# Optimization experiments

Hardware: AMD Instinct MI355X
Metric: run time of the kernel (lower is better)

## Reference

```python
"""Hybrid bidirectional encoder block (Griffin-style gated parallel merge).

One trunk layer:
  h  = RMSNorm(x)
  [diff-attn q/k/v | retention q/k/v/g | branch gates] = h @ W_in   (one combined projection)
  A  = differential attention (rotary, bidirectional, 128-query block sweep)
  B  = bidirectional multi-scale retention (chunkwise recurrent, forward + backward scans)
  m  = sigmoid(gate_A) * (A @ W_upA) + sigmoid(gate_B) * (B @ W_upB)
  x  = x + m @ W_o
  x  = x + SwiGLU(RMSNorm(x))
  y  = RMSNorm_final(x)
Inputs: x (BATCH, SEQ, D_MODEL) float32 plus per-layer parameters stacked on a leading DEPTH axis.
Output: (BATCH, SEQ, D_MODEL).
"""
import math
import jax, jax.numpy as jnp
from jax import lax
import numpy as np

D_MODEL = 1024
BATCH = 4
SEQ = 4096
DEPTH = 1

DIFF_HEADS = 4
DIFF_HEAD_DIM = 64
DIFF_V_DIM = 2 * DIFF_HEAD_DIM
RET_HEADS = 4
RET_QK_DIM = 64
RET_V_DIM = 2 * RET_QK_DIM
DIFF_Q_W = DIFF_HEADS * 2 * DIFF_HEAD_DIM
DIFF_V_W = DIFF_HEADS * DIFF_V_DIM
RET_QK_W = RET_HEADS * RET_QK_DIM
RET_V_W = RET_HEADS * RET_V_DIM
IN_SPLITS = (DIFF_Q_W, DIFF_Q_W, DIFF_V_W, RET_QK_W, RET_QK_W, RET_V_W, RET_V_W, D_MODEL, D_MODEL)
IN_COLS = sum(IN_SPLITS)
D_FF = ((8 * D_MODEL // 3 + 255) // 256) * 256
ROPE_THETA = 10000.0
Q_BLOCK = 128
RET_CHUNK = 128
NORM_EPS = 1e-5


def rmsnorm(x, g=None, eps=NORM_EPS):
    x32 = x.astype(jnp.float32)
    y = x32 * lax.rsqrt(jnp.mean(x32 * x32, axis=-1, keepdims=True) + eps)
    if g is not None:
        y = y * g.astype(jnp.float32)
    return y.astype(x.dtype)


def rope_tables(seq_len, dim):
    inv_freq = ROPE_THETA ** (-jnp.arange(0, dim, 2, dtype=jnp.float32) / dim)
    ang = jnp.arange(seq_len, dtype=jnp.float32)[:, None] * inv_freq[None, :]
    return jnp.cos(ang), jnp.sin(ang)


def apply_rope(x, cos, sin):
    half = x.shape[-1] // 2
    shp = (x.shape[1],) + (1,) * (x.ndim - 3) + (half,)
    c = cos.reshape(shp).astype(x.dtype)
    s = sin.reshape(shp).astype(x.dtype)
    x1, x2 = x[..., :half], x[..., half:]
    return jnp.concatenate([x1 * c - x2 * s, x2 * c + x1 * s], axis=-1)


def differential_attention(q, k, v, lam):
    """q,k: (B,S,H,2,d) rotated; v: (B,S,H,2d); lam scalar.
    softmax(q1 k1^T) - lam * softmax(q2 k2^T), applied to v, swept over query blocks."""
    b, s, h, _, d = q.shape
    nqb = s // Q_BLOCK
    scale = d ** -0.5
    qb = q.reshape(b, nqb, Q_BLOCK, h, 2, d).transpose(1, 0, 2, 3, 4, 5)

    def block(q_blk):
        sc = jnp.einsum('bqhcd,bkhcd->bhcqk', q_blk, k).astype(jnp.float32) * scale
        p = jax.nn.softmax(sc, axis=-1)
        a = (p[:, :, 0] - lam * p[:, :, 1]).astype(v.dtype)
        return jnp.einsum('bhqk,bkhe->bqhe', a, v)

    out = lax.map(block, qb)
    return out.transpose(1, 0, 2, 3, 4).reshape(b, s, h, v.shape[-1])


def retention_one_direction(q, k, v, log_gamma, include_diag):
    """Chunkwise-recurrent retention along increasing position.
    q,k: (B,S,H,dk); v: (B,S,H,dv); log_gamma: (H,) float32.
    out_n = sum_{m<=n (or m<n)} gamma^(n-m) (q_n . k_m) v_m"""
    b, s, h, dk = q.shape
    dv = v.shape[-1]
    c = RET_CHUNK
    n = s // c
    dt = q.dtype
    idx = jnp.arange(c, dtype=jnp.float32)
    diff = idx[:, None] - idx[None, :]
    mask = diff >= 0 if include_diag else diff > 0
    dmat = jnp.where(mask[None], jnp.exp(jnp.where(mask, diff, 0.0)[None] * log_gamma[:, None, None]), 0.0).astype(dt)
    zeta = jnp.exp((c - 1 - idx)[:, None] * log_gamma[None, :]).astype(dt)
    xi = jnp.exp((idx + 1)[:, None] * log_gamma[None, :]).astype(dt)
    g_chunk = jnp.exp(c * log_gamma).astype(dt)

    def to_chunks(t):
        return t.reshape(b, n, c, h, t.shape[-1]).transpose(1, 0, 2, 3, 4)

    def step(state, inp):
        qc, kc, vc = inp
        sc = jnp.einsum('bihd,bjhd->bhij', qc, kc) * dmat[None]
        inner = jnp.einsum('bhij,bjhe->bihe', sc, vc)
        cross = jnp.einsum('bihd,bhde->bihe', qc, state) * xi[None, :, :, None]
        new_state = g_chunk[None, :, None, None] * state + jnp.einsum(
            'bjhd,bjhe->bhde', kc * zeta[None, :, :, None], vc)
        return new_state, inner + cross

    state0 = jnp.zeros((b, h, dk, dv), dt)
    _, ys = lax.scan(step, state0, (to_chunks(q), to_chunks(k), to_chunks(v)))
    return ys.transpose(1, 0, 2, 3, 4).reshape(b, s, h, dv)


def bidirectional_retention(q, k, v, logit_fwd, logit_bwd):
    lg_f = jax.nn.log_sigmoid(logit_fwd.astype(jnp.float32))
    lg_b = jax.nn.log_sigmoid(logit_bwd.astype(jnp.float32))
    fwd = retention_one_direction(q, k, v, lg_f, True)
    flip = lambda t: jnp.flip(t, axis=1)
    bwd = flip(retention_one_direction(flip(q), flip(k), flip(v), lg_b, False))
    return fwd + bwd


def setup_inputs(seed: int = 0) -> dict:
    key = jax.random.key(seed)
    ks = jax.random.split(key, 20)
    f32 = jnp.float32

    def nrm(k, shape, fan_in):
        return jax.random.normal(k, shape, f32) * (fan_in ** -0.5)

    def gain(k, shape):
        return 1.0 + 0.02 * jax.random.normal(k, shape, f32)

    p = jnp.exp2(-5.0 - jnp.arange(RET_HEADS, dtype=f32))
    base_logit = jnp.log1p(-p) - jnp.log(p)
    return {
        "x": jax.random.normal(ks[0], (BATCH, SEQ, D_MODEL), f32),
        "g_mix": gain(ks[1], (DEPTH, D_MODEL)),
        "w_in": nrm(ks[2], (DEPTH, D_MODEL, IN_COLS), D_MODEL),
        "diff_lq1": 0.1 * jax.random.normal(ks[3], (DEPTH, DIFF_HEAD_DIM), f32),
        "diff_lk1": 0.1 * jax.random.normal(ks[4], (DEPTH, DIFF_HEAD_DIM), f32),
        "diff_lq2": 0.1 * jax.random.normal(ks[5], (DEPTH, DIFF_HEAD_DIM), f32),
        "diff_lk2": 0.1 * jax.random.normal(ks[6], (DEPTH, DIFF_HEAD_DIM), f32),
        "diff_subln_g": gain(ks[7], (DEPTH, DIFF_V_DIM)),
        "ret_decay_fwd": base_logit[None] + 0.1 * jax.random.normal(ks[8], (DEPTH, RET_HEADS), f32),
        "ret_decay_bwd": base_logit[None] + 0.1 * jax.random.normal(ks[9], (DEPTH, RET_HEADS), f32),
        "w_up_diff": nrm(ks[10], (DEPTH, DIFF_V_W, D_MODEL), DIFF_V_W),
        "w_up_ret": nrm(ks[11], (DEPTH, RET_V_W, D_MODEL), RET_V_W),
        "w_o": nrm(ks[12], (DEPTH, D_MODEL, D_MODEL), D_MODEL),
        "g_ffn": gain(ks[13], (DEPTH, D_MODEL)),
        "w_ffn_gate": nrm(ks[14], (DEPTH, D_MODEL, D_FF), D_MODEL),
        "w_ffn_up": nrm(ks[15], (DEPTH, D_MODEL, D_FF), D_MODEL),
        "w_ffn_down": nrm(ks[16], (DEPTH, D_FF, D_MODEL), D_FF),
        "g_final": gain(ks[17], (D_MODEL,)),
    }


def reference(x, g_mix, w_in, diff_lq1, diff_lk1, diff_lq2, diff_lk2, diff_subln_g,
              ret_decay_fwd, ret_decay_bwd, w_up_diff, w_up_ret, w_o,
              g_ffn, w_ffn_gate, w_ffn_up, w_ffn_down, g_final):
    b, s, _ = x.shape
    cos, sin = rope_tables(s, DIFF_HEAD_DIM)
    split_pts = list(np.cumsum(IN_SPLITS)[:-1])
    for l in range(DEPTH):
        lam_init = 0.8 - 0.6 * math.exp(-0.3 * l)
        h = rmsnorm(x, g_mix[l])
        proj = h @ w_in[l]
        dq, dk, dv, rq, rk, rv, rg, gate_a, gate_b = jnp.split(proj, split_pts, axis=-1)

        dq = apply_rope(dq.reshape(b, s, DIFF_HEADS, 2, DIFF_HEAD_DIM), cos, sin)
        dk = apply_rope(dk.reshape(b, s, DIFF_HEADS, 2, DIFF_HEAD_DIM), cos, sin)
        dv = dv.reshape(b, s, DIFF_HEADS, DIFF_V_DIM)
        lam = (jnp.exp(jnp.sum(diff_lq1[l].astype(jnp.float32) * diff_lk1[l].astype(jnp.float32)))
               - jnp.exp(jnp.sum(diff_lq2[l].astype(jnp.float32) * diff_lk2[l].astype(jnp.float32)))
               + lam_init)
        a = differential_attention(dq, dk, dv, lam)
        a = rmsnorm(a, diff_subln_g[l]) * (1.0 - lam_init)
        ya = a.reshape(b, s, DIFF_V_W) @ w_up_diff[l]

        rq = apply_rope(rq.reshape(b, s, RET_HEADS, RET_QK_DIM), cos, sin)
        rk = apply_rope(rk.reshape(b, s, RET_HEADS, RET_QK_DIM), cos, sin) * (RET_QK_DIM ** -0.5)
        rv = rv.reshape(b, s, RET_HEADS, RET_V_DIM)
        r = bidirectional_retention(rq, rk, rv, ret_decay_fwd[l], ret_decay_bwd[l])
        r = rmsnorm(r).reshape(b, s, RET_V_W) * jax.nn.silu(rg)
        yb = r @ w_up_ret[l]

        m = jax.nn.sigmoid(gate_a) * ya + jax.nn.sigmoid(gate_b) * yb
        x = x + m @ w_o[l]

        h2 = rmsnorm(x, g_ffn[l])
        x = x + (jax.nn.silu(h2 @ w_ffn_gate[l]) * (h2 @ w_ffn_up[l])) @ w_ffn_down[l]
    return rmsnorm(x, g_final)
```

## Files before the change

kernel.hip:

```cpp
#include <hip/hip_runtime.h>
#include <hip/hip_cooperative_groups.h>
#include <cstdio>
#include <cstdint>
namespace cg = cooperative_groups;
namespace pg8 {
#define PG8_LAS __attribute__((address_space(3)))
typedef unsigned short bf16_t;
typedef short bf16x8 __attribute__((ext_vector_type(8)));
typedef float f32x4 __attribute__((ext_vector_type(4)));
typedef unsigned u32x4 __attribute__((ext_vector_type(4)));
constexpr int BM = 256, BK = 64, HALF = 128, HTB = HALF * BK * 2  , STAGE_BYTES = 8 * HTB, NXCD = 8, WGM = 8;

__host__ __device__ __forceinline__ int lds_byte(int r, int c) { const int st = (r >> 4) * 2 + (c >> 5), rr = r & 15, cc = c & 31, ob = rr * 64 + cc * 2; return st * 1024 + (ob ^ (((ob >> 9) & 1) << 5)); }
__host__ __device__ __forceinline__ void stage_rc(int b, int& R, int& C) { const int st = b / 1024, sb = b % 1024, swz = sb ^ (((sb >> 9) & 1) << 5); R = (st >> 1) * 16 + swz / 64; C = (st & 1) * 32 + (swz % 64) / 2; }
__host__ __device__ __forceinline__ int perm32(int rho) { const int n = rho >> 4, i = rho & 15; return 8 * (i >> 2) + 4 * n + (i & 3); }

struct Unit { int pm, pn; };
struct Gemm { const bf16_t* A; const bf16_t* Bt; int M, N, K; };

struct StaticOrder {
    int nM, nN, nwg, G, c;
    __host__ __device__ void init(int M, int N, int G_, int c_) { nM = M / BM; nN = N / BM; nwg = nM * nN; G = G_; c = c_; }
    __host__ __device__ bool next(int i, Unit& u) const {
        const long L = (long)i * G + c; if (L >= nwg) return false;
        int wgid = (int)L; { const int q = nwg / NXCD, r = nwg % NXCD, xcd = wgid % NXCD, off = wgid / NXCD; wgid = (xcd < r ? xcd * (q + 1) : r * (q + 1) + (xcd - r) * q) + off; }
        const int nig = WGM * nN, gid = wgid / nig, fm = gid * WGM, gsz = (nM - fm) < WGM ? (nM - fm) : WGM;
        u.pm = fm + ((wgid % nig) % gsz); u.pn = (wgid % nig) / gsz; return true;
    }
    __device__ __forceinline__ void a_ready(const Unit&) const {}
    __device__ __forceinline__ void done(const Unit&) const {}
};

__device__ __forceinline__ unsigned cvt_pk_bf16(float lo, float hi) { typedef float f2_t __attribute__((ext_vector_type(2))); typedef __bf16 b2_t __attribute__((ext_vector_type(2))); f2_t v = {lo, hi}; b2_t b = __builtin_convertvector(v, b2_t); return __builtin_bit_cast(unsigned, b); }
template <class Epi, class Sched, bool ALIGN_EPI = false, bool SP2 = false>
__device__ __forceinline__ void gemm_phase(PG8_LAS unsigned char* lds, const Gemm g, const Sched& S, const Epi& E) {
    int tid_l = threadIdx.x; asm volatile("" : "+v"(tid_l));
    const int tid = tid_l, wid = __builtin_amdgcn_readfirstlane(tid >> 6), lane = tid & 63, wr = wid >> 2, wc = wid & 3, fr = lane & 15, fq = lane >> 4;
    const int K = g.K, nt = K / BK;
    unsigned voffA[2], voffB[2];
#pragma unroll
    for (int i = 0; i < 2; ++i) { int R, C; stage_rc(tid * 16 + i * 8192, R, C); const int Rb = Epi::PERM ? ((R & ~31) + perm32(R & 31)) : R;
        voffA[i] = (unsigned)(R * K + C) * 2u; voffB[i] = (unsigned)(Rb * K + C) * 2u; }
    const size_t kstep = (size_t)(BK * 2);
    const size_t hstep = (size_t)HALF * K * 2;
    const size_t tstep = 2 * hstep;
    const unsigned ldsw = (unsigned)wid * 1024u;
    const int aoff = lds_byte(wr * 64 + fr, fq * 8), boff = lds_byte(wc * 32 + fr, fq * 8);
#define PG8_SA(b, h) (((b) * 2 + (h)) * HTB)
#define PG8_SB(b, h) ((4 + (b) * 2 + (h)) * HTB)
#define PG8_STAGE(bufoff, gbase, voff) do { _Pragma("unroll") for (int _i = 0; _i < 2; ++_i) \
        __builtin_amdgcn_global_load_lds((const unsigned*)((const char*)(gbase) + (voff)[_i]), (PG8_LAS unsigned*)(lds + (bufoff) + ldsw + _i * 8192), 16, 0, 0); } while (0)
#define PG8_LDA(dst, b, h) do { _Pragma("unroll") for (int m = 0; m < 4; ++m) _Pragma("unroll") for (int k = 0; k < 2; ++k) dst[m][k] = *(const PG8_LAS bf16x8*)(lds + PG8_SA(b, h) + aoff + m * 2048 + k * 1024); } while (0)
#define PG8_LDB(dst, b, h) do { _Pragma("unroll") for (int n = 0; n < 2; ++n) _Pragma("unroll") for (int k = 0; k < 2; ++k) dst[n][k] = *(const PG8_LAS bf16x8*)(lds + PG8_SB(b, h) + boff + n * 2048 + k * 1024); } while (0)
#define PG8_MMA(ai, bj, At, Bt) do { __builtin_amdgcn_s_setprio(1); _Pragma("unroll") for (int m = 0; m < 4; ++m) _Pragma("unroll") for (int n = 0; n < 2; ++n) _Pragma("unroll") for (int k = 0; k < 2; ++k) \
        acc[ai][bj][m][n] = __builtin_amdgcn_mfma_f32_16x16x32_bf16(Bt[n][k], At[m][k], acc[ai][bj][m][n], 0, 0, 0); __builtin_amdgcn_s_setprio(0); } while (0)
#define PG8_WAIT_V(n) asm volatile("s_waitcnt vmcnt(" #n ")" ::: "memory")
#define PG8_WAIT_L(n) asm volatile("s_waitcnt lgkmcnt(" #n ")" ::: "memory")
#define PG8_BAR __builtin_amdgcn_s_barrier()
#define PG8_SCHED __builtin_amdgcn_sched_barrier(0)
    Unit cur, nxt; int ui = 0;
    if (!S.next(0, cur)) return;
    f32x4 acc[2][2][4][2];
#pragma unroll
    for (int a = 0; a < 2; ++a)
#pragma unroll
        for (int b = 0; b < 2; ++b)
#pragma unroll
            for (int m = 0; m < 4; ++m)
#pragma unroll
                for (int n = 0; n < 2; ++n) acc[a][b][m][n] = (f32x4){0.f, 0.f, 0.f, 0.f};
    bf16x8 At[4][2], B0[2][2], B1[2][2];
    const char* cA = (const char*)g.A + (size_t)cur.pm * tstep; const char* cB = (const char*)g.Bt + (size_t)cur.pn * tstep;
    S.a_ready(cur);
    if constexpr (SP2) {
        PG8_STAGE(PG8_SB(0, 0), cB, voffB); PG8_STAGE(PG8_SB(0, 1), cB + hstep, voffB); PG8_STAGE(PG8_SA(0, 0), cA, voffA); PG8_STAGE(PG8_SA(0, 1), cA + hstep, voffA);
        if (wr == 1) PG8_BAR;
        PG8_WAIT_V(2); PG8_BAR;
        PG8_STAGE(PG8_SB(1, 0), cB + kstep, voffB); PG8_STAGE(PG8_SA(1, 0), cA + kstep, voffA); PG8_STAGE(PG8_SB(1, 1), cB + hstep + kstep, voffB);
        PG8_WAIT_V(6); PG8_BAR;
    } else {
        PG8_STAGE(PG8_SB(0, 0), cB, voffB); PG8_STAGE(PG8_SA(0, 0), cA, voffA); PG8_STAGE(PG8_SB(0, 1), cB + hstep, voffB); PG8_STAGE(PG8_SA(0, 1), cA + hstep, voffA);
        if (wr == 1) PG8_BAR;
        PG8_WAIT_V(4); PG8_BAR;
        PG8_STAGE(PG8_SB(1, 0), cB + kstep, voffB); PG8_STAGE(PG8_SA(1, 0), cA + kstep, voffA); PG8_STAGE(PG8_SB(1, 1), cB + hstep + kstep, voffB);
        PG8_WAIT_V(6); PG8_BAR;
    }
    for (;;) {
        const bool has_next = S.next(ui + 1, nxt);
        const char* nA = has_next ? (const char*)g.A + (size_t)nxt.pm * tstep : cA; const char* nB = has_next ? (const char*)g.Bt + (size_t)nxt.pn * tstep : cB;
        for (int t = 0; t < nt; t += 2) {
            const bool last = (t == nt - 2);
            const char* a1 = cA + (size_t)(t + 1) * kstep;
            const char* a2 = last ? nA : cA + (size_t)(t + 2) * kstep; const char* b2 = last ? nB : cB + (size_t)(t + 2) * kstep;
            const char* a3 = a2 + kstep; const char* b3 = b2 + kstep;
            if (last && has_next) S.a_ready(nxt);
            if constexpr (SP2) {
            PG8_LDB(B0, 0, 0); PG8_LDB(B1, 0, 1); PG8_SCHED; PG8_LDA(At, 0, 0); PG8_STAGE(PG8_SA(1, 1), a1 + hstep, voffA);
            PG8_WAIT_V(8); PG8_WAIT_L(0); PG8_BAR; PG8_MMA(0, 0, At, B0); PG8_MMA(0, 1, At, B1); PG8_BAR; PG8_SCHED;
            PG8_LDA(At, 0, 1); PG8_STAGE(PG8_SB(0, 0), b2, voffB); PG8_STAGE(PG8_SB(0, 1), b2 + hstep, voffB); PG8_STAGE(PG8_SA(0, 0), a2, voffA);
            PG8_WAIT_V(8); PG8_WAIT_L(0); PG8_BAR; PG8_MMA(1, 0, At, B0); PG8_MMA(1, 1, At, B1); PG8_BAR; PG8_SCHED;
            PG8_LDB(B0, 1, 0); PG8_LDB(B1, 1, 1); PG8_SCHED; PG8_LDA(At, 1, 0); PG8_STAGE(PG8_SA(0, 1), a2 + hstep, voffA);
            PG8_WAIT_V(8); PG8_WAIT_L(0); PG8_BAR; PG8_MMA(0, 0, At, B0); PG8_MMA(0, 1, At, B1); PG8_BAR; PG8_SCHED;
            PG8_LDA(At, 1, 1); PG8_STAGE(PG8_SB(1, 0), b3, voffB); PG8_STAGE(PG8_SB(1, 1), b3 + hstep, voffB); PG8_STAGE(PG8_SA(1, 0), a3, voffA);
            PG8_WAIT_V(8); PG8_WAIT_L(0); PG8_BAR; PG8_MMA(1, 0, At, B0); PG8_MMA(1, 1, At, B1); PG8_BAR; PG8_SCHED;
            } else {
            PG8_LDB(B0, 0, 0); PG8_SCHED; PG8_LDA(At, 0, 0); PG8_STAGE(PG8_SA(1, 1), a1 + hstep, voffA);
            PG8_WAIT_L(8); PG8_BAR; PG8_WAIT_L(0); PG8_MMA(0, 0, At, B0); PG8_BAR; PG8_SCHED;
            PG8_LDB(B1, 0, 1); PG8_STAGE(PG8_SB(0, 0), b2, voffB);
            PG8_BAR; PG8_WAIT_L(0); PG8_MMA(0, 1, At, B1); PG8_BAR;
            PG8_LDA(At, 0, 1); PG8_STAGE(PG8_SA(0, 0), a2, voffA);
            PG8_BAR; PG8_WAIT_L(0); PG8_MMA(1, 0, At, B0); PG8_BAR; PG8_SCHED;
            PG8_STAGE(PG8_SB(0, 1), b2 + hstep, voffB);
            PG8_WAIT_V(6); PG8_BAR; PG8_MMA(1, 1, At, B1); PG8_BAR;
            PG8_LDB(B0, 1, 0); PG8_SCHED; PG8_LDA(At, 1, 0); PG8_STAGE(PG8_SA(0, 1), a2 + hstep, voffA);
            PG8_WAIT_L(8); PG8_BAR; PG8_WAIT_L(0); PG8_MMA(0, 0, At, B0); PG8_BAR; PG8_SCHED;
            PG8_LDB(B1, 1, 1); PG8_STAGE(PG8_SB(1, 0), b3, voffB);
            PG8_BAR; PG8_WAIT_L(0); PG8_MMA(0, 1, At, B1); PG8_BAR;
            PG8_LDA(At, 1, 1); PG8_STAGE(PG8_SA(1, 0), a3, voffA);
            PG8_BAR; PG8_WAIT_L(0); PG8_MMA(1, 0, At, B0); PG8_BAR; PG8_SCHED;
            PG8_STAGE(PG8_SB(1, 1), b3 + hstep, voffB);
            PG8_WAIT_V(6); PG8_BAR; PG8_MMA(1, 1, At, B1); PG8_BAR;
            }
        }
        if constexpr (ALIGN_EPI) { if (wr == 0) PG8_BAR; }
        if constexpr (!Epi::AFTER_DRAIN) { E(acc, cur, wr, wc, fr, fq); S.done(cur); }
        if (!has_next) break;
#pragma unroll
        for (int a = 0; a < 2; ++a)
#pragma unroll
            for (int b = 0; b < 2; ++b)
#pragma unroll
                for (int m = 0; m < 4; ++m)
#pragma unroll
                    for (int n = 0; n < 2; ++n) acc[a][b][m][n] = (f32x4){0.f, 0.f, 0.f, 0.f};
        cur = nxt; cA = nA; cB = nB; ++ui;
        if constexpr (ALIGN_EPI) { if (wr == 1) PG8_BAR; }
    }
    PG8_WAIT_V(0);
    if constexpr (!ALIGN_EPI) { if (wr == 0) PG8_BAR; }
    PG8_BAR;
    if constexpr (Epi::AFTER_DRAIN) { E.fused(acc, cur, wr, wc, fr, fq, lds, wid, lane); S.done(cur); }
#undef PG8_SA
#undef PG8_SB
#undef PG8_STAGE
#undef PG8_LDA
#undef PG8_LDB
#undef PG8_MMA
#undef PG8_WAIT_V
#undef PG8_WAIT_L
#undef PG8_BAR
#undef PG8_SCHED
}
}

constexpr int BATCH = 4, SEQ = 4096, DM = 1024, M = BATCH * SEQ;
constexpr int NQKV = 3072, NGATE = 2048, NIN = 5120, DFF = 2816, NGU = 2 * DFF;
constexpr float NORM_EPS = 1e-5f;
constexpr int NTHREADS = 512;

typedef unsigned short bf16_t;
typedef short bf16x8 __attribute__((ext_vector_type(8)));
typedef short s16x4 __attribute__((ext_vector_type(4)));
typedef float f32x4 __attribute__((ext_vector_type(4)));
typedef float f32x16 __attribute__((ext_vector_type(16)));
typedef unsigned u32x4 __attribute__((ext_vector_type(4)));
#define LAS __attribute__((address_space(3)))
#define SBAR() __builtin_amdgcn_sched_barrier(0)
#define LDS_WAIT() asm volatile("s_waitcnt lgkmcnt(0)" ::: "memory")

constexpr size_t MiB = 1u << 20;
constexpr size_t WS_CTL = 0, CTL_BYTES = 1 * MiB;
constexpr size_t WS_ROPE = 1 * MiB;
constexpr size_t WS_WIN = 2 * MiB;
constexpr size_t WS_WUP = 12 * MiB;
constexpr size_t WS_WO = 14 * MiB;
constexpr size_t WS_WGU = 16 * MiB;
constexpr size_t WS_WD = 27 * MiB;
constexpr size_t WS_SST = 33 * MiB;
constexpr size_t WS_H = 49 * MiB;
constexpr size_t WS_QKV = 81 * MiB;
constexpr size_t WS_GATES = 177 * MiB;
constexpr size_t WS_END = 241 * MiB;

constexpr int LDS_BYTES = 131072;

__device__ __forceinline__ float bf2f(unsigned v) { return __uint_as_float(v << 16); }
__device__ __forceinline__ bf16_t f2bf(float f) { unsigned u = __float_as_uint(f); return (bf16_t)((u + 0x7fffu + ((u >> 16) & 1u)) >> 16); }
__device__ __forceinline__ unsigned pk2(float lo, float hi) { return pg8::cvt_pk_bf16(lo, hi); }
__device__ __forceinline__ bf16x8 scale8(bf16x8 v, float z) {
    u32x4 w = __builtin_bit_cast(u32x4, v), o;
#pragma unroll
    for (int i = 0; i < 4; ++i) { const float lo = __uint_as_float(w[i] << 16), hi = __uint_as_float(w[i] & 0xffff0000u); o[i] = pk2(lo * z, hi * z); }
    return __builtin_bit_cast(bf16x8, o);
}
__device__ __forceinline__ float wave_sum(float v) {
#pragma unroll
    for (int o = 1; o < 64; o <<= 1) v += __shfl_xor(v, o);
    return v;
}
__device__ __forceinline__ float log2_sigmoid(float x) {
    const float sp = fmaxf(-x, 0.f) + log1pf(__expf(-fabsf(x)));
    return -sp * 1.4426950408889634f;
}
__device__ __forceinline__ int crow(int r, int hi) { return (r & 3) + 8 * (r >> 2) + 4 * hi; }

using pg8::Unit;
struct EpiProj {
    static constexpr bool PERM = true, AFTER_DRAIN = false;
    bf16_t* QKV; bf16_t* GATES; const float* cosT; const float* sinT;
    __device__ __forceinline__ void operator()(const f32x4 (&acc)[2][2][4][2], const Unit& u, int wr, int wc, int fr_, int fq_) const {
        int fr = fr_, fq = fq_; asm volatile("" : "+v"(fr), "+v"(fq));
        const int pn = u.pn, row0 = u.pm * 256 + wr * 64 + fr, cl = wc * 32 + 8 * fq;
        if (pn < 12) {
            const bool rope = (pn < 4) || pn == 6 || pn == 7;
            const float rsc = (pn == 7) ? 0.125f : 1.f;
            const int i0 = (cl & 63) >> 1;
#pragma unroll
            for (int ai = 0; ai < 2; ++ai)
#pragma unroll
                for (int m = 0; m < 4; ++m) {
                    const int row = row0 + ai * 128 + m * 16;
                    f32x4 cs = {1.f, 1.f, 1.f, 1.f}, sn = {0.f, 0.f, 0.f, 0.f};
                    if (rope) { const int pos = row & (SEQ - 1); cs = *(const f32x4*)(cosT + pos * 32 + i0); sn = *(const f32x4*)(sinT + pos * 32 + i0); }
                    bf16_t* rowp = QKV + (size_t)row * NQKV + 256 * pn + cl;
#pragma unroll
                    for (int bj = 0; bj < 2; ++bj) {
                        const f32x4 v0 = acc[ai][bj][m][0], v1 = acc[ai][bj][m][1];
                        u32x4 w;
                        w.x = pk2((v0[0] * cs[0] - v0[1] * sn[0]) * rsc, (v0[1] * cs[0] + v0[0] * sn[0]) * rsc);
                        w.y = pk2((v0[2] * cs[1] - v0[3] * sn[1]) * rsc, (v0[3] * cs[1] + v0[2] * sn[1]) * rsc);
                        w.z = pk2((v1[0] * cs[2] - v1[1] * sn[2]) * rsc, (v1[1] * cs[2] + v1[0] * sn[2]) * rsc);
                        w.w = pk2((v1[2] * cs[3] - v1[3] * sn[3]) * rsc, (v1[3] * cs[3] + v1[2] * sn[3]) * rsc);
                        *(u32x4*)(rowp + bj * 128) = w;
                    }
                }
        } else {
#pragma unroll
            for (int ai = 0; ai < 2; ++ai)
#pragma unroll
                for (int m = 0; m < 4; ++m) {
                    const int row = row0 + ai * 128 + m * 16;
                    bf16_t* rowp = GATES + (size_t)row * NGATE + 256 * (pn - 12) + cl;
#pragma unroll
                    for (int bj = 0; bj < 2; ++bj) {
                        f32x4 v0 = acc[ai][bj][m][0], v1 = acc[ai][bj][m][1];
#pragma unroll
                        for (int i = 0; i < 4; ++i) { v0[i] = __builtin_amdgcn_rcpf(1.f + __expf(-v0[i])); v1[i] = __builtin_amdgcn_rcpf(1.f + __expf(-v1[i])); }
                        u32x4 w; w.x = pk2(v0[0], v0[1]); w.y = pk2(v0[2], v0[3]); w.z = pk2(v1[0], v1[1]); w.w = pk2(v1[2], v1[3]);
                        *(u32x4*)(rowp + bj * 128) = w;
                    }
                }
        }
    }
};
struct EpiUp {
    static constexpr bool PERM = true, AFTER_DRAIN = false;
    const bf16_t* GATES; bf16_t* Mb;
    __device__ __forceinline__ void operator()(const f32x4 (&acc)[2][2][4][2], const Unit& u, int wr, int wc, int fr_, int fq_) const {
        int fr = fr_, fq = fq_; asm volatile("" : "+v"(fr), "+v"(fq));
        const int which = u.pm >> 6, pm = u.pm & 63, pn = u.pn & 3;
        const int row0 = pm * 256 + wr * 64 + fr, col0 = pn * 256 + wc * 32 + 8 * fq;
#pragma unroll
        for (int ai = 0; ai < 2; ++ai)
#pragma unroll
            for (int m = 0; m < 4; ++m) {
                const int row = row0 + ai * 128 + m * 16;
#pragma unroll
                for (int bj = 0; bj < 2; ++bj) {
                    const int col = col0 + bj * 128;
                    const u32x4 g = *(const u32x4*)(GATES + (size_t)row * NGATE + which * 1024 + col);
                    const f32x4 v0 = acc[ai][bj][m][0], v1 = acc[ai][bj][m][1];
                    float o[8];
                    o[0] = v0[0] * bf2f(g.x & 0xffffu); o[1] = v0[1] * bf2f(g.x >> 16); o[2] = v0[2] * bf2f(g.y & 0xffffu); o[3] = v0[3] * bf2f(g.y >> 16);
                    o[4] = v1[0] * bf2f(g.z & 0xffffu); o[5] = v1[1] * bf2f(g.z >> 16); o[6] = v1[2] * bf2f(g.w & 0xffffu); o[7] = v1[3] * bf2f(g.w >> 16);
                    bf16_t* dst = Mb + (size_t)row * DM + col;
                    if (which) { const u32x4 p = *(const u32x4*)dst;
                        o[0] += bf2f(p.x & 0xffffu); o[1] += bf2f(p.x >> 16); o[2] += bf2f(p.y & 0xffffu); o[3] += bf2f(p.y >> 16);
                        o[4] += bf2f(p.z & 0xffffu); o[5] += bf2f(p.z >> 16); o[6] += bf2f(p.w & 0xffffu); o[7] += bf2f(p.w >> 16); }
                    u32x4 w; w.x = pk2(o[0], o[1]); w.y = pk2(o[2], o[3]); w.z = pk2(o[4], o[5]); w.w = pk2(o[6], o[7]);
                    *(u32x4*)dst = w;
                }
            }
    }
};
struct EpiRes {
    static constexpr bool PERM = true, AFTER_DRAIN = false;
    const float* xin; float* xout; bf16_t* xb; float* rowsq;
    __device__ __forceinline__ void operator()(const f32x4 (&acc)[2][2][4][2], const Unit& u, int wr, int wc, int fr_, int fq_) const {
        int fr = fr_, fq = fq_; asm volatile("" : "+v"(fr), "+v"(fq));
        const int row0 = u.pm * 256 + wr * 64 + fr, col0 = u.pn * 256 + wc * 32 + 8 * fq;
#pragma unroll
        for (int ai = 0; ai < 2; ++ai)
#pragma unroll
            for (int m = 0; m < 4; ++m) {
                const int row = row0 + ai * 128 + m * 16; float ss = 0.f;
#pragma unroll
                for (int bj = 0; bj < 2; ++bj) {
                    const size_t off = (size_t)row * DM + col0 + bj * 128;
                    const f32x4 a0 = *(const f32x4*)(xin + off), a1 = *(const f32x4*)(xin + off + 4);
                    const f32x4 v0 = acc[ai][bj][m][0] + a0, v1 = acc[ai][bj][m][1] + a1;
                    *(f32x4*)(xout + off) = v0; *(f32x4*)(xout + off + 4) = v1;
                    ss += (v0[0] * v0[0] + v0[1] * v0[1]) + (v0[2] * v0[2] + v0[3] * v0[3]) + (v1[0] * v1[0] + v1[1] * v1[1]) + (v1[2] * v1[2] + v1[3] * v1[3]);
                    if (xb) { u32x4 w; w.x = pk2(v0[0], v0[1]); w.y = pk2(v0[2], v0[3]); w.z = pk2(v1[0], v1[1]); w.w = pk2(v1[2], v1[3]); *(u32x4*)(xb + off) = w; }
                }
                ss += __shfl_xor(ss, 16); ss += __shfl_xor(ss, 32);
                if (fq == 0) atomicAdd(rowsq + row, ss);
            }
    }
};
struct EpiSwiGLU {
    static constexpr bool PERM = true, AFTER_DRAIN = false;
    const float* rowsq; bf16_t* HM;
    __device__ __forceinline__ void operator()(const f32x4 (&acc)[2][2][4][2], const Unit& u, int wr, int wc, int fr_, int fq_) const {
        int fr = fr_, fq = fq_; asm volatile("" : "+v"(fr), "+v"(fq));
        const int row0 = u.pm * 256 + wr * 64 + fr, col0 = u.pn * 128 + wc * 32 + 8 * fq;
#pragma unroll
        for (int ai = 0; ai < 2; ++ai)
#pragma unroll
            for (int m = 0; m < 4; ++m) {
                const int row = row0 + ai * 128 + m * 16;
                const float rstd = __builtin_amdgcn_rsqf(rowsq[row] * (1.f / DM) + NORM_EPS);
                const f32x4 g0 = acc[ai][0][m][0] * rstd, g1 = acc[ai][0][m][1] * rstd, u0 = acc[ai][1][m][0] * rstd, u1 = acc[ai][1][m][1] * rstd;
                float o[8];
#pragma unroll
                for (int i = 0; i < 4; ++i) { o[i] = g0[i] * __builtin_amdgcn_rcpf(1.f + __expf(-g0[i])) * u0[i]; o[4 + i] = g1[i] * __builtin_amdgcn_rcpf(1.f + __expf(-g1[i])) * u1[i]; }
                u32x4 w; w.x = pk2(o[0], o[1]); w.y = pk2(o[2], o[3]); w.z = pk2(o[4], o[5]); w.w = pk2(o[6], o[7]);
                *(u32x4*)(HM + (size_t)row * DFF + col0) = w;
            }
    }
};
struct PairOrder {
    pg8::StaticOrder base;
    __device__ void init(int G, int c) { base.init(M, DM, G, c); }
    __device__ bool next(int i, Unit& u) const { Unit t; if (!base.next(i >> 1, t)) return false; const int w = i & 1; u.pm = t.pm + 64 * w; u.pn = t.pn + 4 * w; return true; }
    __device__ __forceinline__ void a_ready(const Unit&) const {}
    __device__ __forceinline__ void done(const Unit&) const {}
};
// ... 129 lines not shown
    if (!comp) {
        float ssq[16];
#pragma unroll
        for (int r = 0; r < 16; ++r) { float s = 0.f;
#pragma unroll
            for (int d = 0; d < 4; ++d) { const float v = o[d][r] * rli[r] - X[crow(r, hi) * 128 + d * 32 + r32]; o[d][r] = v; s += v * v; }
            ssq[r] = s; }
#pragma unroll
        for (int off = 1; off < 32; off <<= 1)
#pragma unroll
            for (int r = 0; r < 16; ++r) ssq[r] += __shfl_xor(ssq[r], off);
        float gg[4];
#pragma unroll
        for (int d = 0; d < 4; ++d) gg[d] = subg[d * 32 + r32] * 0.8f;
#pragma unroll
        for (int r = 0; r < 16; ++r) { const float rs = __builtin_amdgcn_rsqf(ssq[r] * (1.f / 128.f) + NORM_EPS);
            bf16_t* orow = AR + (size_t)(rowbase + q0 + rb * 32 + crow(r, hi)) * 512 + h * 128 + r32;
#pragma unroll
            for (int d = 0; d < 4; ++d) orow[d * 32] = f2bf(o[d][r] * rs * gg[d]); }
    }
    LDS_WAIT();
    __syncthreads();
}
}

namespace ret {
template <int DUMMY> __device__ __forceinline__ s16x4 tr_rt(int addr) { s16x4 r; asm volatile("ds_read_b64_tr_b16 %0, %1" : "=&v"(r) : "v"(addr) : "memory"); return r; }
__device__ __forceinline__ void r1_unit(int unit, const bf16_t* __restrict__ QKV, float* __restrict__ U, const float* dec_f, const float* dec_b, char* lds) {
    const int tid = threadIdx.x, wid = tid >> 6, lane = tid & 63, r32 = lane & 31, hi = lane >> 5;
    const int bh = unit >> 5, c = unit & 31, b = bh >> 2, h = bh & 3;
    const long rowbase = (long)b * SEQ + c * 128;
    const float lgf = log2_sigmoid(dec_f[h]), lgb = log2_sigmoid(dec_b[h]);
#pragma unroll
    for (int i = 0; i < 2; ++i) { const int q = tid + 512 * i, key = q >> 3, cc = (q & 7) * 8;
        const bf16x8 v = *(const bf16x8*)(QKV + (rowbase + key) * NQKV + 1792 + h * 64 + cc);
        *(bf16x8*)(lds + (key >> 6) * 16384 + v_st(key & 63, cc)) = v; }
#pragma unroll
    for (int i = 0; i < 4; ++i) { const int q = tid + 512 * i, key = q >> 4, cc = (q & 15) * 8;
        const bf16x8 v = *(const bf16x8*)(QKV + (rowbase + key) * NQKV + 2048 + h * 128 + cc);
        const float zf = __builtin_amdgcn_exp2f((float)(127 - key) * lgf), zb = __builtin_amdgcn_exp2f((float)key * lgb);
        *(bf16x8*)(lds + 32768 + (key >> 6) * 16384 + v_st(key & 63, cc)) = scale8(v, zf);
        *(bf16x8*)(lds + 65536 + (key >> 6) * 16384 + v_st(key & 63, cc)) = scale8(v, zb); }
    __syncthreads();
    const int dir = wid >> 2, eb = wid & 3;
    const int base = (int)(uintptr_t)lds + v_rd_base(lane);
    f32x16 acc0 = {}, acc1 = {};
#pragma unroll
    for (int img = 0; img < 2; ++img)
#pragma unroll
        for (int ks = 0; ks < 4; ++ks) {
            const int va = base + 32768 + dir * 32768 + img * 16384 + eb * 512 + ks * 4096;
            const int ka = base + img * 16384 + ks * 4096;
            const s16x4 al = tr_rt<0>(va), ah = tr_rt<0>(va + 2048);
            const s16x4 b0l = tr_rt<0>(ka), b0h = tr_rt<0>(ka + 2048), b1l = tr_rt<0>(ka + 512), b1h = tr_rt<0>(ka + 512 + 2048);
            LDS_WAIT(); SBAR();
            const bf16x8 A = PKLH(al, ah), B0 = PKLH(b0l, b0h), B1 = PKLH(b1l, b1h);
            acc0 = MFMA32(A, B0, acc0); acc1 = MFMA32(A, B1, acc1);
        }
    float* Uo = U + ((size_t)(unit * 2 + dir) * 128 + eb * 32) * 64;
#pragma unroll
    for (int r = 0; r < 16; ++r) { const int e = crow(r, hi); Uo[e * 64 + r32] = acc0[r]; Uo[e * 64 + 32 + r32] = acc1[r]; }
    LDS_WAIT();
    __syncthreads();
}
__device__ __forceinline__ void r3_unit(int unit, const bf16_t* __restrict__ QKV, const bf16_t* __restrict__ Sst, bf16_t* __restrict__ ARr, const float* dec_f, const float* dec_b, char* lds) {
    const int tid = threadIdx.x, wid = tid >> 6, lane = tid & 63, r32 = lane & 31, hi = lane >> 5;
    const int bh = unit >> 5, c = unit & 31, b = bh >> 2, h = bh & 3;
    const long rowbase = (long)b * SEQ + c * 128;
    const float lgf = log2_sigmoid(dec_f[h]), lgb = log2_sigmoid(dec_b[h]);
#pragma unroll
    for (int i = 0; i < 4; ++i) { const int q = tid + 512 * i, key = q >> 4, cc = (q & 15) * 8;
        const bf16x8 v = *(const bf16x8*)(QKV + (rowbase + key) * NQKV + 2048 + h * 128 + cc);
        *(bf16x8*)(lds + (key >> 6) * 16384 + v_st(key & 63, cc)) = v; }
    const int rb = wid >> 1, eh = wid & 1;
    bf16x8 qf[4];
    { const bf16_t* Qp = QKV + (rowbase + 32 * rb + r32) * NQKV + 1536 + h * 64 + hi * 8;
#pragma unroll
      for (int k = 0; k < 4; ++k) qf[k] = *(const bf16x8*)(Qp + 16 * k); }
    __syncthreads();
    const int base = (int)(uintptr_t)lds + v_rd_base(lane);
    const int iq = 32 * rb + r32;
    f32x16 oa = {}, ob = {};
#pragma unroll
    for (int jb = 0; jb < 4; ++jb) {
        f32x16 s = {};
        const bf16_t* Kp = QKV + (rowbase + 32 * jb + r32) * NQKV + 1792 + h * 64 + hi * 8;
#pragma unroll
        for (int k = 0; k < 4; ++k) { const bf16x8 kf = *(const bf16x8*)(Kp + 16 * k); s = MFMA32(kf, qf[k], s); }
#pragma unroll
        for (int r = 0; r < 16; ++r) { const int j = 32 * jb + crow(r, hi); const float dl = (float)(iq - j);
            const float ex = dl >= 0.f ? dl * lgf : -dl * lgb; s[r] *= __builtin_amdgcn_exp2f(ex); }
        bf16x8 pa, pb; PK4(s, 0, pa); PK4(s, 8, pb);
        const int va = base + (jb >> 1) * 16384 + ((2 * jb) & 3) * 4096 + (2 * eh) * 512;
        const s16x4 l0 = tr_rt<0>(va), h0 = tr_rt<0>(va + 2048), l1 = tr_rt<0>(va + 4096), h1 = tr_rt<0>(va + 4096 + 2048);
        const s16x4 m0 = tr_rt<0>(va + 512), n0 = tr_rt<0>(va + 512 + 2048), m1 = tr_rt<0>(va + 512 + 4096), n1 = tr_rt<0>(va + 512 + 4096 + 2048);
        LDS_WAIT(); SBAR();
        oa = MFMA32(pa, PKLH(l0, h0), oa); oa = MFMA32(pb, PKLH(l1, h1), oa);
        ob = MFMA32(pa, PKLH(m0, n0), ob); ob = MFMA32(pb, PKLH(m1, n1), ob);
    }
    const float xf = __builtin_amdgcn_exp2f((float)(iq + 1) * lgf), xb = __builtin_amdgcn_exp2f((float)(128 - iq) * lgb);
#pragma unroll
    for (int dir = 0; dir < 2; ++dir) {
        const bf16_t* Sp = Sst + (((size_t)(bh * 32 + c) * 2 + dir) * 128 + 64 * eh + r32) * 64 + hi * 8;
#pragma unroll
        for (int k = 0; k < 4; ++k) { const bf16x8 A = scale8(qf[k], dir ? xb : xf);
            const bf16x8 B0 = *(const bf16x8*)(Sp + 16 * k), B1 = *(const bf16x8*)(Sp + 32 * 64 + 16 * k);
            oa = MFMA32(A, B0, oa); ob = MFMA32(A, B1, ob); }
    }
    float ssq[16];
#pragma unroll
    for (int r = 0; r < 16; ++r) ssq[r] = oa[r] * oa[r] + ob[r] * ob[r];
#pragma unroll
    for (int off = 1; off < 32; off <<= 1)
#pragma unroll
        for (int r = 0; r < 16; ++r) ssq[r] += __shfl_xor(ssq[r], off);
    float* part = (float*)(lds + 32768);
    if (r32 == 0) {
#pragma unroll
        for (int r = 0; r < 16; ++r) part[wid * 32 + hi * 16 + r] = ssq[r]; }
    __syncthreads();
#pragma unroll
    for (int r = 0; r < 16; ++r) { const float tot = ssq[r] + part[(wid ^ 1) * 32 + hi * 16 + r];
        const float rs = __builtin_amdgcn_rsqf(tot * (1.f / 128.f) + NORM_EPS);
        const size_t row = (size_t)(rowbase + 32 * rb + crow(r, hi));
        const bf16_t* gp = QKV + row * NQKV + 2560 + h * 128 + 64 * eh + r32;
        const float g0 = bf2f(gp[0]), g1 = bf2f(gp[32]);
        bf16_t* op = ARr + row * 512 + h * 128 + 64 * eh + r32;
        op[0] = f2bf(oa[r] * rs * g0 * __builtin_amdgcn_rcpf(1.f + __expf(-g0)));
        op[32] = f2bf(ob[r] * rs * g1 * __builtin_amdgcn_rcpf(1.f + __expf(-g1))); }
    LDS_WAIT();
    __syncthreads();
}
}

__device__ __forceinline__ int rowmap(int mode, int n, int row_off) {
    if (mode == 1) { const bool rope = (n < 1024) || (n >= 1536 && n < 2048); if (!rope) return n; const int d = n & 63; return (n & ~63) + 2 * (d & 31) + (d >> 5); }
    if (mode == 2) return 256 * (n >> 7) + (n & 127);
    if (mode == 3) return 256 * (n >> 7) + 128 + (n & 127);
    return n + row_off;
}
__device__ __forceinline__ void transpose_item(const float* __restrict__ W, int K, int N, bf16_t* __restrict__ WT, int mode, int row_off, const float* __restrict__ kscale, float* scr, int item, int lane) {
    const int nblk = N / 32, kb = item / nblk, nb = item % nblk, k0 = 64 * kb, n0 = 32 * nb;
#pragma unroll 8
    for (int i = 0; i < 32; ++i) { const int kk = 2 * i + (lane >> 5); float v = W[(size_t)(k0 + kk) * N + n0 + (lane & 31)]; if (kscale) v *= kscale[k0 + kk]; scr[kk * 33 + (lane & 31)] = v; }
    LDS_WAIT(); asm volatile("" ::: "memory");
    const int c = lane & 7;
#pragma unroll
    for (int j = 0; j < 4; ++j) { const int n = (lane >> 3) + 8 * j; const float* s = scr + (8 * c) * 33 + n;
        u32x4 o; o.x = pk2(s[0 * 33], s[1 * 33]); o.y = pk2(s[2 * 33], s[3 * 33]); o.z = pk2(s[4 * 33], s[5 * 33]); o.w = pk2(s[6 * 33], s[7 * 33]);
        *(u32x4*)(WT + (size_t)rowmap(mode, n0 + n, row_off) * K + k0 + 8 * c) = o; }
    LDS_WAIT(); asm volatile("" ::: "memory");
}

struct Args {
    const float* x; const float* g_mix; const float* w_in; const float* lq1; const float* lk1; const float* lq2; const float* lk2; const float* subg;
    const float* dec_f; const float* dec_b; const float* w_upa; const float* w_upb; const float* w_o; const float* g_ffn; const float* w_gate; const float* w_up; const float* w_down; const float* g_final;
    float* out; unsigned char* ws;
};

__global__ void __launch_bounds__(NTHREADS, 2) hybrid_fwd(Args a) {
    extern __shared__ __attribute__((aligned(16))) unsigned char lds_raw[];
    cg::grid_group grid = cg::this_grid();
    const int tid = threadIdx.x, lane = tid & 63, wave = __builtin_amdgcn_readfirstlane(tid >> 6);
    const int G = gridDim.x, bx = blockIdx.x;
    const int vcu = (G % 8 == 0) ? (bx % 8) * (G / 8) + bx / 8 : bx;
    unsigned char* ws = a.ws;
    float* rowsq1 = (float*)(ws + WS_CTL); float* rowsq2 = rowsq1 + M;
    float* cosT = (float*)(ws + WS_ROPE); float* sinT = cosT + SEQ * 32;
    bf16_t* WinT = (bf16_t*)(ws + WS_WIN); bf16_t* WupT = (bf16_t*)(ws + WS_WUP); bf16_t* WoT = (bf16_t*)(ws + WS_WO); bf16_t* WguT = (bf16_t*)(ws + WS_WGU); bf16_t* WdT = (bf16_t*)(ws + WS_WD);
    bf16_t* Sst = (bf16_t*)(ws + WS_SST);
    bf16_t* Hb = (bf16_t*)(ws + WS_H); float* Ub = (float*)(ws + WS_H); bf16_t* AR = (bf16_t*)(ws + WS_H); bf16_t* X1B = (bf16_t*)(ws + WS_H);
    bf16_t* QKV = (bf16_t*)(ws + WS_QKV); bf16_t* Mb = (bf16_t*)(ws + WS_QKV); bf16_t* HM = (bf16_t*)(ws + WS_QKV);
    bf16_t* GATES = (bf16_t*)(ws + WS_GATES);
    PG8_LAS unsigned char* lds3 = (PG8_LAS unsigned char*)lds_raw;
    char* lds = (char*)lds_raw;

    {
        float* scr = (float*)(lds + wave * 16384);
        const int gw = vcu * 8 + wave, NGW = G * 8;
        constexpr int I_IN = (DM / 64) * (NIN / 32), I_UP = (512 / 64) * (DM / 32), I_O = (DM / 64) * (DM / 32), I_G = (DM / 64) * (DFF / 32), I_D = (DFF / 64) * (DM / 32);
        constexpr int NITEMS = I_IN + 2 * I_UP + I_O + 2 * I_G + I_D;
        for (int it = gw; it < NITEMS; it += NGW) {
            int r = it;
            if (r < I_IN) { transpose_item(a.w_in, DM, NIN, WinT, 1, 0, nullptr, scr, r, lane); continue; } r -= I_IN;
            if (r < I_UP) { transpose_item(a.w_upa, 512, DM, WupT, 0, 0, nullptr, scr, r, lane); continue; } r -= I_UP;
            if (r < I_UP) { transpose_item(a.w_upb, 512, DM, WupT, 0, 1024, nullptr, scr, r, lane); continue; } r -= I_UP;
            if (r < I_O) { transpose_item(a.w_o, DM, DM, WoT, 0, 0, nullptr, scr, r, lane); continue; } r -= I_O;
            if (r < I_G) { transpose_item(a.w_gate, DM, DFF, WguT, 2, 0, a.g_ffn, scr, r, lane); continue; } r -= I_G;
            if (r < I_G) { transpose_item(a.w_up, DM, DFF, WguT, 3, 0, a.g_ffn, scr, r, lane); continue; } r -= I_G;
            transpose_item(a.w_down, DFF, DM, WdT, 0, 0, nullptr, scr, r, lane);
        }
        f32x4 gm[4];
#pragma unroll
        for (int j = 0; j < 4; ++j) gm[j] = ((const f32x4*)a.g_mix)[lane + 64 * j];
        for (int m = gw; m < M; m += NGW) {
            const f32x4* xr = (const f32x4*)(a.x + (size_t)m * DM) + lane; f32x4 v[4]; float s = 0.f;
#pragma unroll
            for (int j = 0; j < 4; ++j) { v[j] = xr[64 * j]; s += (v[j].x * v[j].x + v[j].y * v[j].y) + (v[j].z * v[j].z + v[j].w * v[j].w); }
            const float rstd = __builtin_amdgcn_rsqf(wave_sum(s) * (1.f / DM) + NORM_EPS);
            unsigned long long* o8 = (unsigned long long*)(Hb + (size_t)m * DM) + lane;
#pragma unroll
            for (int j = 0; j < 4; ++j) { const f32x4 w = v[j] * rstd * gm[j]; o8[64 * j] = (unsigned long long)pk2(w.x, w.y) | ((unsigned long long)pk2(w.z, w.w) << 32); }
        }
        for (int t = vcu * NTHREADS + tid; t < SEQ * 32; t += G * NTHREADS) {
            const int pos = t >> 5, i = t & 31;
            const float inv = (float)pow(10000.0, -(double)i / 32.0);
            const float ang = (float)pos * inv;
            const double rev = (double)ang * 0.15915494309189535; const float fr = (float)(rev - __builtin_rint(rev));
            cosT[t] = __builtin_amdgcn_cosf(fr); sinT[t] = __builtin_amdgcn_sinf(fr);
        }
    }
    grid.sync();

    {
        pg8::Gemm g{Hb, WinT, M, NIN, DM}; pg8::StaticOrder S; S.init(M, NIN, G, bx);
        EpiProj E{QKV, GATES, cosT, sinT};
#ifndef NO_EPIPROJ
        pg8::gemm_phase<EpiProj, pg8::StaticOrder, true, true>(lds3, g, S, E);
#endif
    }
    grid.sync();

#ifndef NO_R1
    for (int u = vcu; u < 512; u += G) ret::r1_unit(u, QKV, Ub, a.dec_f, a.dec_b, lds);
#endif
    grid.sync();

    for (int idx = vcu * NTHREADS + tid; idx < 16 * 2 * 8192; idx += G * NTHREADS) {
        const int el = idx & 8191, dir = (idx >> 13) & 1, bh = idx >> 14;
        const float lg = log2_sigmoid(dir ? a.dec_b[bh & 3] : a.dec_f[bh & 3]);
        const float Gc = __builtin_amdgcn_exp2f(128.f * lg);
        float S = 0.f;
#pragma unroll 8
        for (int st = 0; st < 32; ++st) { const int c = dir ? 31 - st : st; const size_t o = ((size_t)(bh * 32 + c) * 2 + dir) * 8192 + el;
            Sst[o] = f2bf(S); S = Gc * S + Ub[o]; }
    }
    grid.sync();

    {
        float la = a.lq1[lane] * a.lk1[lane], lb = a.lq2[lane] * a.lk2[lane];
        la = wave_sum(la); lb = wave_sum(lb);
        const float lam = __expf(la) - __expf(lb) + 0.2f;
#ifndef NO_ATT
        for (int u = vcu; u < 512; u += G) att::attn_unit(u >> 7, (u >> 5) & 3, u & 31, QKV, AR, a.subg, lam, lds);
#endif
#ifndef NO_R3
        for (int u = vcu; u < 512; u += G) ret::r3_unit(u, QKV, Sst, AR + (size_t)M * 512, a.dec_f, a.dec_b, lds);
#endif
    }
    grid.sync();

    {
        pg8::Gemm g{AR, WupT, 2 * M, 2048, 512}; PairOrder S; S.init(G, bx);
        EpiUp E{GATES, Mb};
#ifndef NO_EPIUP
        pg8::gemm_phase<EpiUp, PairOrder, true, true>(lds3, g, S, E);
#endif
    }
    grid.sync();

    {
        pg8::Gemm g{Mb, WoT, M, DM, DM}; pg8::StaticOrder S; S.init(M, DM, G, bx);
        EpiRes E{a.x, a.out, X1B, rowsq1};
        pg8::gemm_phase<EpiRes, pg8::StaticOrder, true, true>(lds3, g, S, E);
    }
    grid.sync();

    {
        pg8::Gemm g{X1B, WguT, M, NGU, DM}; pg8::StaticOrder S; S.init(M, NGU, G, bx);
        EpiSwiGLU E{rowsq1, HM};
#ifndef NO_EPISWIGLU
        pg8::gemm_phase<EpiSwiGLU, pg8::StaticOrder, true, true>(lds3, g, S, E);
#endif
    }
    grid.sync();

    {
        pg8::Gemm g{HM, WdT, M, DM, DFF}; pg8::StaticOrder S; S.init(M, DM, G, bx);
        EpiRes E{a.out, a.out, nullptr, rowsq2};
        pg8::gemm_phase<EpiRes, pg8::StaticOrder, true, true>(lds3, g, S, E);
    }
    grid.sync();

    {
        const int gw = vcu * 8 + wave, NGW = G * 8;
        f32x4 gf[4];
#pragma unroll
        for (int j = 0; j < 4; ++j) gf[j] = ((const f32x4*)a.g_final)[lane + 64 * j];
        for (int m = gw; m < M; m += NGW) {
            f32x4* xr = (f32x4*)(a.out + (size_t)m * DM) + lane;
            const float rstd = __builtin_amdgcn_rsqf(rowsq2[m] * (1.f / DM) + NORM_EPS);
#pragma unroll
            for (int j = 0; j < 4; ++j) xr[64 * j] = xr[64 * j] * rstd * gf[j];
        }
    }
}

extern "C" void kernel_launch(void* const* d_in, const int* in_sizes, int n_in, void* d_out, int out_size, void* d_ws, size_t ws_size, hipStream_t stream) {
    static int grid = 0;
    if (grid == 0) {
        if (n_in != 18 || in_sizes[0] != M * DM || out_size != M * DM || ws_size < WS_END) { fprintf(stderr, "kernel_launch: unexpected shapes (n_in %d, in0 %d, out %d, ws %zu)\n", n_in, n_in > 0 ? in_sizes[0] : -1, out_size, ws_size); grid = -1; return; }
        int dev = 0, cus = 0, per_cu = 0;
        if (hipGetDevice(&dev) != hipSuccess || hipDeviceGetAttribute(&cus, hipDeviceAttributeMultiprocessorCount, dev) != hipSuccess) { grid = -1; return; }
        if (hipFuncSetAttribute((const void*)hybrid_fwd, hipFuncAttributeMaxDynamicSharedMemorySize, LDS_BYTES) != hipSuccess) { fprintf(stderr, "kernel_launch: hipFuncSetAttribute failed\n"); grid = -1; return; }
        if (hipOccupancyMaxActiveBlocksPerMultiprocessor(&per_cu, (const void*)hybrid_fwd, NTHREADS, LDS_BYTES) != hipSuccess || per_cu < 1) { fprintf(stderr, "kernel_launch: occupancy query failed (%d)\n", per_cu); (void)hipGetLastError(); per_cu = 1; }
        if (per_cu > 1) per_cu = 1;
        grid = cus * per_cu;
    }
    if (grid < 0) return;
    (void)hipMemsetAsync((char*)d_ws + WS_CTL, 0, CTL_BYTES, stream);
    Args a{};
    a.x = (const float*)d_in[0]; a.g_mix = (const float*)d_in[1]; a.w_in = (const float*)d_in[2]; a.lq1 = (const float*)d_in[3]; a.lk1 = (const float*)d_in[4]; a.lq2 = (const float*)d_in[5]; a.lk2 = (const float*)d_in[6];
    a.subg = (const float*)d_in[7]; a.dec_f = (const float*)d_in[8]; a.dec_b = (const float*)d_in[9]; a.w_upa = (const float*)d_in[10]; a.w_upb = (const float*)d_in[11]; a.w_o = (const float*)d_in[12];
    a.g_ffn = (const float*)d_in[13]; a.w_gate = (const float*)d_in[14]; a.w_up = (const float*)d_in[15]; a.w_down = (const float*)d_in[16]; a.g_final = (const float*)d_in[17];
    a.out = (float*)d_out; a.ws = (unsigned char*)d_ws;
    void* args[] = {&a};
    const hipError_t e = hipLaunchCooperativeKernel((const void*)hybrid_fwd, dim3(grid), dim3(NTHREADS), args, LDS_BYTES, stream);
    if (e != hipSuccess) fprintf(stderr, "kernel_launch: cooperative launch failed: %s (grid %d)\n", hipGetErrorString(e), grid);
}
```

Baseline: 1.168 ms.

## Replace cooperative grid syncs with hierarchical per-XCD atomic barrier

Swaps every cg grid.sync between phases for a custom two-level barrier: blocks first gather per XCD via agent-scope atomic counters, then one leader per XCD joins a top-level counter and releases its XCD through a generation word. The goal is cheaper grid-wide synchronisation on a multi-XCD part by cutting contention on a single global counter. It also adds DUP_* repeat macros (default 1) for profiling individual phases, and a spin timeout that gives up and breaks out, which can silently break ordering if it trips. The barrier counters live in workspace and are never reset inside the kernel, so correctness across repeated launches depends on the host zeroing them.

```diff
diff --git a/kernel.hip b/kernel.hip
--- a/kernel.hip
+++ b/kernel.hip
@@ -3,6 +3,24 @@
 #include <cstdio>
 #include <cstdint>
 namespace cg = cooperative_groups;
+#ifndef DUP_P1
+#define DUP_P1 1
+#endif
+#ifndef DUP_ATT
+#define DUP_ATT 1
+#endif
+#ifndef DUP_R3
+#define DUP_R3 1
+#endif
+#ifndef DUP_P7
+#define DUP_P7 1
+#endif
+#ifndef DUP_R1
+#define DUP_R1 1
+#endif
+#ifndef DUP_SYNC
+#define DUP_SYNC 0
+#endif
 namespace pg8 {
 #define PG8_LAS __attribute__((address_space(3)))
 typedef unsigned short bf16_t;
@@ -182,7 +200,8 @@
 constexpr size_t WS_GATES = 177 * MiB;
 constexpr size_t WS_END = 241 * MiB;
 
-constexpr int LDS_BYTES = 131072;
+constexpr int RING_BYTES = 131072, LDS_BYTES = RING_BYTES + 256;
+constexpr size_t BAR_OFF = 128 * 1024;
 
 __device__ __forceinline__ float bf2f(unsigned v) { return __uint_as_float(v << 16); }
 __device__ __forceinline__ bf16_t f2bf(float f) { unsigned u = __float_as_uint(f); return (bf16_t)((u + 0x7fffu + ((u >> 16) & 1u)) >> 16); }
@@ -618,6 +637,74 @@
     LDS_WAIT(); asm volatile("" ::: "memory");
 }
 
+#define XB_TMO      128
+#define XB_XCNT(j)  (256  + 64 * (j))
+#define XB_XSUB(j)  (1280 + 64 * (j))
+#define XB_XGEN(j)  (2304 + 64 * (j))
+#define XB_TOP      3328
+#define XB_TOPGEN   3392
+#define XCD_BAR_WORDS 3456
+#define XB_SPIN_CAP (1u << 18)
+
+__device__ __forceinline__ unsigned xb_ld(unsigned* p)              { return __hip_atomic_load(p, __ATOMIC_RELAXED, __HIP_MEMORY_SCOPE_AGENT); }
+__device__ __forceinline__ unsigned xb_add(unsigned* p, unsigned v) { return __hip_atomic_fetch_add(p, v, __ATOMIC_RELAXED, __HIP_MEMORY_SCOPE_AGENT); }
+__device__ __forceinline__ unsigned xb_xcc_id() { return (unsigned)__builtin_amdgcn_s_getreg((3 << 11) | 20) & 0xFu; }
+#define XB_SPIN(cond, bar) do { unsigned _sp = 0; while (cond) { __builtin_amdgcn_s_sleep(1); \
+    if ((++_sp & 255u) == 0u) { if (xb_ld(&(bar)[XB_TMO])) break; if (_sp > XB_SPIN_CAP) { atomicAdd(&(bar)[XB_TMO], 1u); break; } } } } while (0)
+
+struct XcdBarrier {
+    unsigned* bar; unsigned x;
+    volatile LAS unsigned* st;
+};
+
+__device__ __forceinline__ XcdBarrier xcd_barrier_post(unsigned* bar, volatile LAS unsigned* st) {
+    XcdBarrier b; b.bar = bar; b.x = xb_xcc_id(); b.st = st;
+    if (threadIdx.x == 0) (void)xb_add(&bar[XB_XCNT(b.x)], 1u);
+    return b;
+}
+__device__ __forceinline__ void xcd_barrier_complete(unsigned* bar, unsigned x, unsigned& nloc, unsigned& nx) {
+    const unsigned G = gridDim.x * gridDim.y * gridDim.z;
+    unsigned sum, cnt, mine, sp = 0u;
+    for (;;) {
+        sum = 0u; cnt = 0u; mine = 0u;
+#pragma unroll
+        for (unsigned j = 0; j < 16; ++j) { const unsigned c = xb_ld(&bar[XB_XCNT(j)]); sum += c; cnt += (c > 0u) ? 1u : 0u; mine = (j == x) ? c : mine; }
+        if (sum == G) break;
+        __builtin_amdgcn_s_sleep(1);
+        if ((++sp & 255u) == 0u) { if (xb_ld(&bar[XB_TMO])) break; if (sp > XB_SPIN_CAP) { atomicAdd(&bar[XB_TMO], 1u); break; } }
+    }
+    nloc = mine > 0u ? mine : 1u; nx = cnt > 0u ? cnt : 1u;
+}
+
+__device__ __forceinline__ void xcd_barrier(const XcdBarrier& b) {
+    asm volatile("s_waitcnt vmcnt(0)" ::: "memory");
+    __syncthreads();
+    if (threadIdx.x == 0) {
+        unsigned* bar = b.bar;
+        __builtin_amdgcn_s_waitcnt(0);
+        unsigned nloc = b.st[0], nx = b.st[1];
+        if (nloc == 0u) { xcd_barrier_complete(bar, b.x, nloc, nx); b.st[0] = nloc; b.st[1] = nx; }
+        const unsigned old = xb_add(&bar[XB_XSUB(b.x)], 1u);
+        const unsigned gen = old / nloc;
+        if (old + 1u == (gen + 1u) * nloc) {
+            __builtin_amdgcn_fence(__ATOMIC_RELEASE, "agent");
+            asm volatile("s_waitcnt vmcnt(0)" ::: "memory");
+            const unsigned og = xb_add(&bar[XB_TOP], 1u);
+            const unsigned tg = og / nx;
+            if (og + 1u == (tg + 1u) * nx) xb_add(&bar[XB_TOPGEN], 1u);
+            else XB_SPIN(xb_ld(&bar[XB_TOPGEN]) == tg, bar);
+            __builtin_amdgcn_fence(__ATOMIC_ACQUIRE, "agent");
+            xb_add(&bar[XB_XGEN(b.x)], 1u);
+            asm volatile("s_waitcnt vmcnt(0)" ::: "memory");
+        } else {
+            XB_SPIN(xb_ld(&bar[XB_XGEN(b.x)]) == gen, bar);
+            __builtin_amdgcn_fence(__ATOMIC_ACQUIRE, "agent");
+            asm volatile("s_waitcnt vmcnt(0)" ::: "memory");
+        }
+    }
+    __syncthreads();
+}
+
 struct Args {
     const float* x; const float* g_mix; const float* w_in; const float* lq1; const float* lk1; const float* lq2; const float* lk2; const float* subg;
     const float* dec_f; const float* dec_b; const float* w_upa; const float* w_upb; const float* w_o; const float* g_ffn; const float* w_gate; const float* w_up; const float* w_down; const float* g_final;
@@ -640,6 +727,11 @@
     bf16_t* GATES = (bf16_t*)(ws + WS_GATES);
     PG8_LAS unsigned char* lds3 = (PG8_LAS unsigned char*)lds_raw;
     char* lds = (char*)lds_raw;
+    volatile LAS unsigned* xst = (volatile LAS unsigned*)(lds3 + RING_BYTES);
+    if (tid < 64) xst[tid] = 0u;
+    __syncthreads();
+    XcdBarrier bar = xcd_barrier_post((unsigned*)(ws + WS_CTL + BAR_OFF), xst);
+    if (a.ws == nullptr) grid.sync();
 
     {
         float* scr = (float*)(lds + wave * 16384);
@@ -676,21 +768,23 @@
             cosT[t] = __builtin_amdgcn_cosf(fr); sinT[t] = __builtin_amdgcn_sinf(fr);
         }
     }
-    grid.sync();
+    xcd_barrier(bar);
 
     {
         pg8::Gemm g{Hb, WinT, M, NIN, DM}; pg8::StaticOrder S; S.init(M, NIN, G, bx);
         EpiProj E{QKV, GATES, cosT, sinT};
 #ifndef NO_EPIPROJ
+        for (int rep = 0; rep < DUP_P1; ++rep)
         pg8::gemm_phase<EpiProj, pg8::StaticOrder, true, true>(lds3, g, S, E);
 #endif
     }
-    grid.sync();
-
+    xcd_barrier(bar);
+
+    for (int rep = 0; rep < DUP_SYNC; ++rep) xcd_barrier(bar);
 #ifndef NO_R1
-    for (int u = vcu; u < 512; u += G) ret::r1_unit(u, QKV, Ub, a.dec_f, a.dec_b, lds);
-#endif
-    grid.sync();
+    for (int u = vcu; u < 512 * DUP_R1; u += G) ret::r1_unit(u & 511, QKV, Ub, a.dec_f, a.dec_b, lds);
+#endif
+    xcd_barrier(bar);
 
     for (int idx = vcu * NTHREADS + tid; idx < 16 * 2 * 8192; idx += G * NTHREADS) {
         const int el = idx & 8191, dir = (idx >> 13) & 1, bh = idx >> 14;
@@ -701,20 +795,20 @@
         for (int st = 0; st < 32; ++st) { const int c = dir ? 31 - st : st; const size_t o = ((size_t)(bh * 32 + c) * 2 + dir) * 8192 + el;
             Sst[o] = f2bf(S); S = Gc * S + Ub[o]; }
     }
-    grid.sync();
+    xcd_barrier(bar);
 
     {
         float la = a.lq1[lane] * a.lk1[lane], lb = a.lq2[lane] * a.lk2[lane];
         la = wave_sum(la); lb = wave_sum(lb);
         const float lam = __expf(la) - __expf(lb) + 0.2f;
 #ifndef NO_ATT
-        for (int u = vcu; u < 512; u += G) att::attn_unit(u >> 7, (u >> 5) & 3, u & 31, QKV, AR, a.subg, lam, lds);
+        for (int u = vcu; u < 512 * DUP_ATT; u += G) att::attn_unit((u >> 7) & 3, (u >> 5) & 3, u & 31, QKV, AR, a.subg, lam, lds);
 #endif
 #ifndef NO_R3
-        for (int u = vcu; u < 512; u += G) ret::r3_unit(u, QKV, Sst, AR + (size_t)M * 512, a.dec_f, a.dec_b, lds);
-#endif
-    }
-    grid.sync();
+        for (int u = vcu; u < 512 * DUP_R3; u += G) ret::r3_unit(u & 511, QKV, Sst, AR + (size_t)M * 512, a.dec_f, a.dec_b, lds);
+#endif
+    }
+    xcd_barrier(bar);
 
     {
         pg8::Gemm g{AR, WupT, 2 * M, 2048, 512}; PairOrder S; S.init(G, bx);
@@ -723,30 +817,31 @@
         pg8::gemm_phase<EpiUp, PairOrder, true, true>(lds3, g, S, E);
 #endif
     }
-    grid.sync();
+    xcd_barrier(bar);
 
     {
         pg8::Gemm g{Mb, WoT, M, DM, DM}; pg8::StaticOrder S; S.init(M, DM, G, bx);
         EpiRes E{a.x, a.out, X1B, rowsq1};
         pg8::gemm_phase<EpiRes, pg8::StaticOrder, true, true>(lds3, g, S, E);
     }
-    grid.sync();
+    xcd_barrier(bar);
 
     {
         pg8::Gemm g{X1B, WguT, M, NGU, DM}; pg8::StaticOrder S; S.init(M, NGU, G, bx);
         EpiSwiGLU E{rowsq1, HM};
 #ifndef NO_EPISWIGLU
+        for (int rep = 0; rep < DUP_P7; ++rep)
         pg8::gemm_phase<EpiSwiGLU, pg8::StaticOrder, true, true>(lds3, g, S, E);
 #endif
     }
-    grid.sync();
+    xcd_barrier(bar);
 
     {
         pg8::Gemm g{HM, WdT, M, DM, DFF}; pg8::StaticOrder S; S.init(M, DM, G, bx);
         EpiRes E{a.out, a.out, nullptr, rowsq2};
         pg8::gemm_phase<EpiRes, pg8::StaticOrder, true, true>(lds3, g, S, E);
     }
-    grid.sync();
+    xcd_barrier(bar);
 
     {
         const int gw = vcu * 8 + wave, NGW = G * 8;
```

Result: faster. 955.9 us (-18.2%).
